# Kernel tuning notes

Measured on AMD Instinct MI355X. Metric: run time of the kernel, lower is better.

## Reference

```python
import math
import jax, jax.numpy as jnp
from jax import lax
import numpy as np

D_MODEL = 1024
BATCH = 8
SEQ = 2048
DEPTH = 2
DEC_BATCH = 128
DEC_SEQ = 4

HEAD_DIM = 128
MIX_WIDTH = D_MODEL // 2
N_HEADS = MIX_WIDTH // HEAD_DIM
N_BRANCH = 3
CONV_W = 4
D_FF = 4 * D_MODEL
CHUNK = 64
EPS = 1e-6

_SPLIT_SIZES = [MIX_WIDTH] * 4 + [N_HEADS] * 2 \
    + [MIX_WIDTH] * 4 + [N_HEADS] * 2 \
    + [MIX_WIDTH] * 4 \
    + [D_MODEL] * N_BRANCH
IN_COLS = sum(_SPLIT_SIZES)


def rmsnorm(x, w):
    xf = x.astype(jnp.float32)
    y = xf * lax.rsqrt(jnp.mean(xf * xf, -1, keepdims=True) + EPS)
    return (y * w.astype(jnp.float32)).astype(x.dtype)


def head_rms(x):
    return x * lax.rsqrt(jnp.mean(x * x, -1, keepdims=True) + EPS)


def l2n(x):
    return x * lax.rsqrt(jnp.sum(x * x, -1, keepdims=True) + EPS)


def heads(x):
    b, t, _ = x.shape
    return x.reshape(b, t, N_HEADS, HEAD_DIM).transpose(0, 2, 1, 3)


def unheads(x):
    b, h, t, d = x.shape
    return x.transpose(0, 2, 1, 3).reshape(b, t, h * d)


def to_chunks(x, c):
    b, h, t = x.shape[:3]
    x = x.reshape(b, h, t // c, c, *x.shape[3:])
    return jnp.moveaxis(x, 2, 0)


def from_chunks(y):
    y = jnp.moveaxis(y, 0, 2)
    return y.reshape(y.shape[0], y.shape[1], -1, *y.shape[4:])


def split_cols(proj):
    idx = [int(i) for i in np.cumsum(_SPLIT_SIZES)[:-1]]
    return jnp.split(proj, idx, axis=-1)


def mlstm_scan(q, k, v, i_log, f_log, C0, n0, m0):
    t_len = q.shape[2]
    c = math.gcd(t_len, CHUNK)
    causal = jnp.tril(jnp.ones((c, c), bool))

    def step(carry, inp):
        C, n, m = carry
        qc, kc, vc, ic, fc = inp
        b = jnp.cumsum(fc, -1)
        a = b + m[..., None]
        D = b[..., :, None] - b[..., None, :] + ic[..., None, :]
        D = jnp.where(causal, D, -jnp.inf)
        mt = jnp.maximum(a, jnp.max(D, -1))
        P = jnp.einsum('bhtd,bhsd->bhts', qc, kc) * jnp.exp(D - mt[..., None])
        w_st = jnp.exp(a - mt)
        num = jnp.einsum('bhts,bhsv->bhtv', P, vc) + w_st[..., None] * jnp.einsum('bhtk,bhkv->bhtv', qc, C)
        den = jnp.sum(P, -1) + w_st * jnp.einsum('bhtk,bhk->bht', qc, n)
        h = num / jnp.maximum(jnp.abs(den), jnp.exp(-mt))[..., None]
        m_new = mt[..., -1]
        ws = jnp.exp(D[..., -1, :] - m_new[..., None])
        wc = jnp.exp(a[..., -1] - m_new)
        C_new = wc[..., None, None] * C + jnp.einsum('bhs,bhsk,bhsv->bhkv', ws, kc, vc)
        n_new = wc[..., None] * n + jnp.einsum('bhs,bhsk->bhk', ws, kc)
        return (C_new, n_new, m_new), h

    xs = tuple(to_chunks(z, c) for z in (q, k, v, i_log, f_log))
    (C, n, m), h = lax.scan(step, (C0, n0, m0), xs)
    return from_chunks(h), C, n, m


def gdn_scan(q, k, v, beta, logg, S0):
    t_len = q.shape[2]
    dv = v.shape[-1]
    c = math.gcd(t_len, CHUNK)
    incl = jnp.tril(jnp.ones((c, c), bool))
    strict = jnp.tril(jnp.ones((c, c), bool), -1)
    eye = jnp.eye(c, dtype=jnp.float32)

    def step(S, inp):
        qc, kc, vc, bc, gc = inp
        G = jnp.cumsum(gc, -1)
        decay = jnp.exp(jnp.where(incl, G[..., :, None] - G[..., None, :], -jnp.inf))
        kk = jnp.einsum('bhtd,bhsd->bhts', kc, kc)
        A = eye + jnp.where(strict, bc[..., :, None] * kk * decay, 0.0)
        rhs = jnp.concatenate([bc[..., None] * vc, (bc * jnp.exp(G))[..., None] * kc], -1)
        sol = lax.linalg.triangular_solve(A, rhs, left_side=True, lower=True, unit_diagonal=True)
        u, w = sol[..., :dv], sol[..., dv:]
        v_new = u - jnp.einsum('bhtk,bhkv->bhtv', w, S)
        qk = jnp.einsum('bhtd,bhsd->bhts', qc, kc) * decay
        o = jnp.einsum('bhtk,bhkv->bhtv', qc * jnp.exp(G)[..., None], S) \
            + jnp.einsum('bhts,bhsv->bhtv', qk, v_new)
        GL = G[..., -1]
        S_new = jnp.exp(GL)[..., None, None] * S \
            + jnp.einsum('bhsk,bhsv->bhkv', kc * jnp.exp(GL[..., None] - G)[..., None], v_new)
        return S_new, o

    xs = tuple(to_chunks(z, c) for z in (q, k, v, beta, logg))
    S, o = lax.scan(step, S0, xs)
    return from_chunks(o), S


def hgrn_scan(q, k, v, f_log, S0):
    t_len = q.shape[2]
    c = math.gcd(t_len, CHUNK)
    incl = jnp.tril(jnp.ones((c, c), bool))

    def step(S, inp):
        qc, kc, vc, fc = inp
        Bc = jnp.cumsum(fc, 2)
        diff = Bc[:, :, :, None, :] - Bc[:, :, None, :, :]
        diff = jnp.where(incl[..., None], diff, -jnp.inf)
        A = jnp.einsum('bhtk,bhsk,bhtsk->bhts', qc, kc, jnp.exp(diff))
        o = jnp.einsum('bhtk,bhkv->bhtv', qc * jnp.exp(Bc), S) + jnp.einsum('bhts,bhsv->bhtv', A, vc)
        BL = Bc[:, :, -1]
        S_new = jnp.exp(BL)[..., None] * S \
            + jnp.einsum('bhsk,bhsv->bhkv', kc * jnp.exp(BL[:, :, None] - Bc), vc)
        return S_new, o

    xs = tuple(to_chunks(z, c) for z in (q, k, v, f_log))
    S, o = lax.scan(step, S0, xs)
    return from_chunks(o), S


def mixer(xn, p, st):
    f32 = jnp.float32
    t_len = xn.shape[1]
    proj = jnp.einsum('btd,dc->btc', xn, p['w_in']).astype(f32)
    (ml_q, ml_k, ml_v, ml_o, ml_i, ml_f,
     gd_q, gd_k, gd_v, gd_z, gd_b, gd_a,
     hg_q, hg_f, hg_i, hg_g,
     gate_a, gate_b, gate_c) = split_cols(proj)
    C0, n0, m0, S0_gd, conv0, S0_hg = st

    i_log = jnp.swapaxes(ml_i + p['ml_i_bias'].astype(f32), 1, 2)
    f_log = jnp.swapaxes(jax.nn.log_sigmoid(ml_f + p['ml_f_bias'].astype(f32)), 1, 2)
    h, C1, n1, m1 = mlstm_scan(heads(ml_q), heads(ml_k) * HEAD_DIM ** -0.5, heads(ml_v),
                               i_log, f_log, C0.astype(f32), n0.astype(f32), m0.astype(f32))
    y_ml = unheads(head_rms(h)) * p['ml_norm_w'].astype(f32) * jax.nn.sigmoid(ml_o)

    qkv = jnp.concatenate([gd_q, gd_k, gd_v], -1)
    buf = jnp.concatenate([conv0.astype(f32), qkv], 1)
    cw = p['gd_conv_w'].astype(f32)
    conv = sum(buf[:, j:j + t_len] * cw[j] for j in range(CONV_W))
    conv = jax.nn.silu(conv)
    conv1 = buf[:, t_len:]
    cq, ck, cv = jnp.split(conv, 3, axis=-1)
    beta = jnp.swapaxes(jax.nn.sigmoid(gd_b), 1, 2)
    logg = jnp.swapaxes(-jnp.exp(p['gd_A_log'].astype(f32))
                        * jax.nn.softplus(gd_a + p['gd_dt_bias'].astype(f32)), 1, 2)
    o_gd, S1_gd = gdn_scan(l2n(heads(cq)) * HEAD_DIM ** -0.5, l2n(heads(ck)), heads(cv),
                           beta, logg, S0_gd.astype(f32))
    y_gd = unheads(head_rms(o_gd) * p['gd_norm_w'].astype(f32)) * jax.nn.silu(gd_z)

    lb = p['hg_lb'].astype(f32)
    g_f = lb + (1.0 - lb) * jax.nn.sigmoid(hg_f)
    k_hg = (1.0 - lb) * jax.nn.sigmoid(-hg_f)
    o_hg, S1_hg = hgrn_scan(heads(jax.nn.silu(hg_q)), heads(k_hg), heads(hg_i),
                            heads(jnp.log(g_f)), S0_hg.astype(f32))
    y_hg = rmsnorm(unheads(o_hg), p['hg_norm_w']) * jax.nn.silu(hg_g)

    ys = jnp.stack([y_ml, y_gd, y_hg], 2)
    br = jnp.einsum('btnw,nwd->btnd', ys, p['w_branch'].astype(f32))
    gates = jax.nn.sigmoid(jnp.stack([gate_a, gate_b, gate_c], 2))
    merged = jnp.sum(gates * br, 2).astype(xn.dtype)
    out = jnp.einsum('btd,de->bte', merged, p['w_out'])
    return out, (C1, n1, m1, S1_gd, conv1, S1_hg)


def run_group(x, states, params):
    new = [[] for _ in range(len(states))]
    for l in range(DEPTH):
        p = {name: arr[l] for name, arr in params.items()}
        mix, st = mixer(rmsnorm(x, p['norm1_w']), p, tuple(s[l] for s in states))
        x = x + mix
        xn = rmsnorm(x, p['norm2_w'])
        hid = jnp.square(jax.nn.relu(xn @ p['w_up']))
        x = x + hid @ p['w_down']
        for lst, s in zip(new, st):
            lst.append(s)
    return x, tuple(jnp.stack(s) for s in new)


def setup_inputs(seed: int = 0) -> dict:
    key = jax.random.key(seed)
    ks = iter(jax.random.split(key, 32))

    def nrm(shape, s):
        return jax.random.normal(next(ks), shape, jnp.float32) * s

    W, H, Dh, D = MIX_WIDTH, N_HEADS, HEAD_DIM, D_MODEL
    dt = jnp.exp(jax.random.uniform(next(ks), (DEPTH, H), jnp.float32, math.log(1e-3), math.log(1e-1)))
    inp = {}
    inp['x_prompt'] = nrm((BATCH, SEQ, D), 1.0)
    inp['x_sample'] = nrm((DEC_BATCH, DEC_SEQ, D), 1.0)
    inp['state_mlstm_C'] = nrm((DEPTH, DEC_BATCH, H, Dh, Dh), 0.3)
    inp['state_mlstm_n'] = nrm((DEPTH, DEC_BATCH, H, Dh), 0.3)
    inp['state_mlstm_m'] = nrm((DEPTH, DEC_BATCH, H), 1.0)
    inp['state_gdn_S'] = nrm((DEPTH, DEC_BATCH, H, Dh, Dh), 0.3)
    inp['state_gdn_conv'] = nrm((DEPTH, DEC_BATCH, CONV_W - 1, 3 * W), 1.0)
    inp['state_hgrn_S'] = nrm((DEPTH, DEC_BATCH, H, Dh, Dh), 0.5)
    inp['norm1_w'] = 1.0 + nrm((DEPTH, D), 0.1)
    inp['w_in'] = nrm((DEPTH, D, IN_COLS), D ** -0.5)
    inp['ml_i_bias'] = nrm((DEPTH, H), 0.1)
    inp['ml_f_bias'] = jnp.linspace(3.0, 6.0, H, dtype=jnp.float32) + nrm((DEPTH, H), 0.1)
    inp['ml_norm_w'] = 1.0 + nrm((DEPTH, W), 0.1)
    inp['gd_conv_w'] = nrm((DEPTH, CONV_W, 3 * W), 0.5)
    inp['gd_A_log'] = jnp.log(jax.random.uniform(next(ks), (DEPTH, H), jnp.float32, 1.0, 16.0))
    inp['gd_dt_bias'] = dt + jnp.log(-jnp.expm1(-dt))
    inp['gd_norm_w'] = 1.0 + nrm((DEPTH, Dh), 0.1)
    inp['hg_lb_logits'] = nrm((DEPTH, W), 0.5)
    inp['hg_norm_w'] = 1.0 + nrm((DEPTH, W), 0.1)
    inp['w_branch'] = nrm((DEPTH, N_BRANCH, W, D), W ** -0.5)
    inp['w_out'] = nrm((DEPTH, D, D), D ** -0.5)
    inp['norm2_w'] = 1.0 + nrm((DEPTH, D), 0.1)
    inp['w_up'] = nrm((DEPTH, D, D_FF), D ** -0.5)
    inp['w_down'] = nrm((DEPTH, D_FF, D), 0.5 * D_FF ** -0.5)
    inp['final_norm_w'] = 1.0 + nrm((D,), 0.1)
    return inp


def reference(x_prompt, x_sample, state_mlstm_C, state_mlstm_n, state_mlstm_m, state_gdn_S,
              state_gdn_conv, state_hgrn_S, norm1_w, w_in, ml_i_bias, ml_f_bias, ml_norm_w,
              gd_conv_w, gd_A_log, gd_dt_bias, gd_norm_w, hg_lb_logits, hg_norm_w, w_branch,
              w_out, norm2_w, w_up, w_down, final_norm_w):
    f32 = jnp.float32
    sm = jax.nn.softmax(hg_lb_logits.astype(f32), axis=0)
    hg_lb = jnp.cumsum(sm, axis=0) - sm[0:1]
    params = dict(norm1_w=norm1_w, w_in=w_in, ml_i_bias=ml_i_bias, ml_f_bias=ml_f_bias,
                  ml_norm_w=ml_norm_w, gd_conv_w=gd_conv_w, gd_A_log=gd_A_log,
                  gd_dt_bias=gd_dt_bias, gd_norm_w=gd_norm_w, hg_lb=hg_lb, hg_norm_w=hg_norm_w,
                  w_branch=w_branch, w_out=w_out, norm2_w=norm2_w, w_up=w_up, w_down=w_down)

    bp = x_prompt.shape[0]
    zero_states = (jnp.zeros((DEPTH, bp, N_HEADS, HEAD_DIM, HEAD_DIM), f32),
                   jnp.zeros((DEPTH, bp, N_HEADS, HEAD_DIM), f32),
# ... rest of the reference not shown
```

## Files before the change

### kernel.hip

```cpp
#include <hip/hip_runtime.h>
#include <hip/hip_cooperative_groups.h>
#include <cstdio>
namespace cg = cooperative_groups;

typedef unsigned short u16;
using bf16x8 = __attribute__((ext_vector_type(8))) short;
using f32x4 = __attribute__((ext_vector_type(4))) float;
typedef float v2f __attribute__((ext_vector_type(2)));

#define DEVI __device__ __forceinline__

constexpr int D = 1024;
constexpr int MP = 16384, MS = 512, M = MP + MS;
constexpr int NPROJ = 6144, NPROJ_PAD = 6272;
constexpr int INC = 9232;
constexpr int DFF = 4096;
constexpr int NTHREADS = 512;
constexpr int LDS_BYTES = 132 * 1024;
constexpr int LDX = 1088, LDH = 4160, LDY = 1600, LDW1 = 1088, LDWB = 576, LDWD = 4160;

constexpr size_t OFF_Y = 0;
constexpr size_t OFF_P_MC = (size_t)M * D;
constexpr size_t OFF_P_MN = OFF_P_MC + 2ull * 8 * 4 * 128 * 128;
constexpr size_t OFF_P_MM = OFF_P_MN + 2ull * 8 * 4 * 128;
// ... 29 lines not shown

struct Params {
  const float *x_prompt, *x_sample, *st_mC, *st_mn, *st_mm, *st_gS, *st_gconv, *st_hS;
  const float *norm1_w, *w_in, *ml_i_bias, *ml_f_bias, *ml_norm_w, *gd_conv_w, *gd_A_log, *gd_dt_bias,
      *gd_norm_w, *hg_lb_logits, *hg_norm_w, *w_branch, *w_out, *norm2_w, *w_up, *w_down, *final_norm_w;
  float* out;
  unsigned char* ws;
};

DEVI u16 f2bf(float f) { unsigned u = __float_as_uint(f); return (u16)((u + 0x7fffu + ((u >> 16) & 1u)) >> 16); }
DEVI unsigned pk2(float lo, float hi) { return (unsigned)f2bf(lo) | ((unsigned)f2bf(hi) << 16); }
DEVI float bflo(unsigned u) { return __uint_as_float(u << 16); }
DEVI float bfhi(unsigned u) { return __uint_as_float(u & 0xffff0000u); }
DEVI float sigm(float x) { return 1.f / (1.f + __expf(-x)); }
DEVI float silu(float x) { return x * sigm(x); }
DEVI float softplus(float x) { return fmaxf(x, 0.f) + log1pf(__expf(-fabsf(x))); }
DEVI int otid() { int t = threadIdx.x; asm volatile("" : "+v"(t)); return t; }
DEVI float wave_sum(float v) {
#pragma unroll
  for (int o = 32; o > 0; o >>= 1) v += __shfl_xor(v, o);
  return v;
}
template <int CTRL> DEVI float dpp_f(float v) {
  return __int_as_float(__builtin_amdgcn_update_dpp(0, __float_as_int(v), CTRL, 0xf, 0xf, false));
}
DEVI float row16_sum(float v) {
  float r;
  asm("s_nop 1\n\tv_add_f32_dpp %0, %1, %1 row_ror:8 row_mask:0xf bank_mask:0xf" : "=v"(r) : "v"(v));
  asm("s_nop 1\n\tv_add_f32_dpp %0, %1, %1 row_ror:4 row_mask:0xf bank_mask:0xf" : "=v"(v) : "v"(r));
  asm("s_nop 1\n\tv_add_f32_dpp %0, %1, %1 row_ror:2 row_mask:0xf bank_mask:0xf" : "=v"(r) : "v"(v));
  asm("s_nop 1\n\tv_add_f32_dpp %0, %1, %1 row_ror:1 row_mask:0xf bank_mask:0xf" : "=v"(v) : "v"(r));
// ... 89 lines not shown
      ss += v[i].x * v[i].x + v[i].y * v[i].y + v[i].z * v[i].z + v[i].w * v[i].w;
    }
    ss = wave_sum(ss);
    const float rstd = rsqrtf(ss * (1.f / 1024.f) + 1e-6f);
#pragma unroll
    for (int i = 0; i < 4; ++i) {
      const float4 wv = ((const float4*)w)[lane + 64 * i];
      float4 o;
      o.x = v[i].x * rstd * wv.x; o.y = v[i].y * rstd * wv.y; o.z = v[i].z * rstd * wv.z; o.w = v[i].w * rstd * wv.w;
      ((float4*)xr)[lane + 64 * i] = o;
    }
  }
}

constexpr int LDS_S = 64;
template <int WMT, int WNT>
DEVI void gemm_core(const u16* __restrict__ A, int lda, const u16* __restrict__ B, int ldb, int K,
                    f32x4 (&acc)[WMT][WNT], u16* smem) {
  constexpr int BM = 64 * WMT, BN = 32 * WNT;
  constexpr int ACH = BM * 8 / NTHREADS, BCH = BN * 8 / NTHREADS;
  u16* sA = smem;
  u16* sB = smem + 2 * BM * LDS_S;
  const int tid = otid(), lane = tid & 63, w = tid >> 6, wm = w >> 1, wn = w & 1;
  const int fr = lane & 15, fq = lane >> 4;
  const int crow = tid >> 3, ckc = tid & 7;
  const int wsw = (ckc ^ (crow & 7)) * 8;
  const int rsw0 = (fq ^ (fr & 7)) * 8;
  static_assert(BCH == 2 && (ACH == 2 || ACH == 4), "chunk counts");
  uint4 pa0, pa1, pa2, pa3, pb0, pb1, qa0, qa1, qa2, qa3, qb0, qb1;
  pa2 = uint4{0, 0, 0, 0}; pa3 = pa2; qa2 = pa2; qa3 = pa2;
  const u16* Ag = A + (size_t)crow * lda + ckc * 8;
  const u16* Bg = B + (size_t)crow * ldb + ckc * 8;
  const int nk = K >> 6;
#define GLOAD(S, KO)                                                                  \
  do {                                                                                \
    S##a0 = *(const uint4*)(Ag + (KO));                                               \
    S##a1 = *(const uint4*)(Ag + (size_t)64 * lda + (KO));                            \
    if (ACH == 4) {                                                                   \
      S##a2 = *(const uint4*)(Ag + (size_t)128 * lda + (KO));                         \
      S##a3 = *(const uint4*)(Ag + (size_t)192 * lda + (KO));                         \
    }                                                                                 \
    S##b0 = *(const uint4*)(Bg + (KO));                                               \
    S##b1 = *(const uint4*)(Bg + (size_t)64 * ldb + (KO));                            \
  } while (0)
#define SSTORE(S, NB)                                                                 \
  do {                                                                                \
    u16* dA = sA + ((NB) * BM + crow) * LDS_S + wsw;                                  \
    u16* dB = sB + ((NB) * BN + crow) * LDS_S + wsw;                                  \
    *(uint4*)(dA) = S##a0;                                                            \
    *(uint4*)(dA + 64 * LDS_S) = S##a1;                                               \
    if (ACH == 4) {                                                                   \
      *(uint4*)(dA + 128 * LDS_S) = S##a2;                                            \
      *(uint4*)(dA + 192 * LDS_S) = S##a3;                                            \
    }                                                                                 \
    *(uint4*)(dB) = S##b0;                                                            \
    *(uint4*)(dB + 64 * LDS_S) = S##b1;                                               \
  } while (0)
#define LOADFR(BUF)                                                                   \
  do {                                                                                \
    const u16* cA = sA + ((BUF) * BM + wm * 16 * WMT + fr) * LDS_S;                   \
    const u16* cB = sB + ((BUF) * BN + wn * 16 * WNT + fr) * LDS_S;                   \
    _Pragma("unroll") for (int ks = 0; ks < 2; ++ks) {                                \
      const int so = rsw0 ^ (ks * 32);                                                \
      _Pragma("unroll") for (int i = 0; i < WMT; ++i) af[ks][i] = *(const bf16x8*)(cA + i * 16 * LDS_S + so);  \
      _Pragma("unroll") for (int j = 0; j < WNT; ++j) bfr[ks][j] = *(const bf16x8*)(cB + j * 16 * LDS_S + so); \
    }                                                                                 \
  } while (0)
#define MFMAS()                                                                       \
  do {                                                                                \
    _Pragma("unroll") for (int ks = 0; ks < 2; ++ks)                                  \
      _Pragma("unroll") for (int i = 0; i < WMT; ++i)                                 \
        _Pragma("unroll") for (int j = 0; j < WNT; ++j)                               \
          acc[i][j] = __builtin_amdgcn_mfma_f32_16x16x32_bf16(bfr[ks][j], af[ks][i], acc[i][j], 0, 0, 0);  \
  } while (0)
  bf16x8 af[2][WMT], bfr[2][WNT];
  GLOAD(p, 0);
  SSTORE(p, 0);
  __builtin_amdgcn_sched_barrier(0);
  GLOAD(q, 64);
  __builtin_amdgcn_sched_barrier(0);
  GLOAD(p, 128);
  __builtin_amdgcn_sched_barrier(0);
  __syncthreads();
#pragma unroll 1
  for (int kt = 0; kt < nk; kt += 2) {
    LOADFR(0);
    __builtin_amdgcn_sched_barrier(0);
    SSTORE(q, 1);
    const int k3 = (kt + 3 < nk) ? kt + 3 : nk - 1;
    GLOAD(q, k3 * 64);
    __builtin_amdgcn_sched_barrier(0);
    MFMAS();
    __builtin_amdgcn_sched_barrier(0);
    __syncthreads();
    LOADFR(1);
    __builtin_amdgcn_sched_barrier(0);
    SSTORE(p, 0);
    const int k4 = (kt + 4 < nk) ? kt + 4 : nk - 1;
    GLOAD(p, k4 * 64);
    __builtin_amdgcn_sched_barrier(0);
    MFMAS();
    __builtin_amdgcn_sched_barrier(0);
    __syncthreads();
  }
#undef GLOAD
#undef SSTORE
#undef LOADFR
#undef MFMAS
}

DEVI bool tile_map(int it, int vcu, int MT, int NT, int& mt, int& nt) {
  const int G = gridDim.x;
  const int t = it * G + vcu;
  if (t >= MT * NT) return false;
  constexpr int GM = 4;
  const int gsize = GM * NT;
  const int g = t / gsize, tl = t - g * gsize;
  int gsz = MT - g * GM;
  if (gsz > GM) gsz = GM;
  mt = g * GM + (tl % gsz);
  nt = tl / gsz;
  return true;
}

template <int WMT, int WNT>
DEVI void zero_acc(f32x4 (&acc)[WMT][WNT]) {
#pragma unroll
  for (int i = 0; i < WMT; ++i)
#pragma unroll
    for (int j = 0; j < WNT; ++j) acc[i][j] = f32x4{0.f, 0.f, 0.f, 0.f};
}


DEVI void gemm_core_big(const u16* __restrict__ A, int lda, const u16* __restrict__ B, int ldb, int K,
                        f32x4 (&acc)[4][8], u16* smem) {
  u16* sA = smem;
  u16* sB = smem + 2 * 256 * LDS_S;
  const int tid = otid(), lane = tid & 63, w = tid >> 6, wm = w >> 1, wn = w & 1;
  const int fr = lane & 15, fq = lane >> 4;
  const int crow = tid >> 3, ckc = tid & 7;
  const int wsw = (ckc ^ (crow & 7)) * 8;
  const int rsw0 = (fq ^ (fr & 7)) * 8;
  uint4 pa0, pa1, pa2, pa3, pb0, pb1, pb2, pb3;
  const u16* Ag = A + (size_t)crow * lda + ckc * 8;
  const u16* Bg = B + (size_t)crow * ldb + ckc * 8;
  const int nk = K >> 6;
#define BGLOAD(KO)                                                                    \
  do {                                                                                \
    pa0 = *(const uint4*)(Ag + (KO));                                                 \
    pa1 = *(const uint4*)(Ag + (size_t)64 * lda + (KO));                              \
    pa2 = *(const uint4*)(Ag + (size_t)128 * lda + (KO));                             \
    pa3 = *(const uint4*)(Ag + (size_t)192 * lda + (KO));                             \
    pb0 = *(const uint4*)(Bg + (KO));                                                 \
    pb1 = *(const uint4*)(Bg + (size_t)64 * ldb + (KO));                              \
    pb2 = *(const uint4*)(Bg + (size_t)128 * ldb + (KO));                             \
    pb3 = *(const uint4*)(Bg + (size_t)192 * ldb + (KO));                             \
  } while (0)
#define BSSTORE(NB)                                                                   \
  do {                                                                                \
    u16* dA = sA + ((NB) * 256 + crow) * LDS_S + wsw;                                 \
    u16* dB = sB + ((NB) * 256 + crow) * LDS_S + wsw;                                 \
    *(uint4*)(dA) = pa0;                                                              \
    *(uint4*)(dA + 64 * LDS_S) = pa1;                                                 \
    *(uint4*)(dA + 128 * LDS_S) = pa2;                                                \
    *(uint4*)(dA + 192 * LDS_S) = pa3;                                                \
    *(uint4*)(dB) = pb0;                                                              \
    *(uint4*)(dB + 64 * LDS_S) = pb1;                                                 \
    *(uint4*)(dB + 128 * LDS_S) = pb2;                                                \
    *(uint4*)(dB + 192 * LDS_S) = pb3;                                                \
  } while (0)
#define BLOADFR(BUF, KS)                                                              \
  do {                                                                                \
    const u16* cA = sA + ((BUF) * 256 + wm * 64 + fr) * LDS_S + (rsw0 ^ ((KS) * 32)); \
    const u16* cB = sB + ((BUF) * 256 + wn * 128 + fr) * LDS_S + (rsw0 ^ ((KS) * 32)); \
    _Pragma("unroll") for (int i = 0; i < 4; ++i) af[i] = *(const bf16x8*)(cA + i * 16 * LDS_S);  \
    _Pragma("unroll") for (int j = 0; j < 8; ++j) bfr[j] = *(const bf16x8*)(cB + j * 16 * LDS_S); \
  } while (0)
#define BMFMAS()                                                                      \
  do {                                                                                \
    _Pragma("unroll") for (int i = 0; i < 4; ++i)                                     \
      _Pragma("unroll") for (int j = 0; j < 8; ++j)                                   \
        acc[i][j] = __builtin_amdgcn_mfma_f32_16x16x32_bf16(bfr[j], af[i], acc[i][j], 0, 0, 0);  \
  } while (0)
#define BHALF(BUF, KNEXT)                                                             \
  do {                                                                                \
    BLOADFR(BUF, 0);                                                                  \
    __builtin_amdgcn_sched_barrier(0);                                                \
    BSSTORE((BUF) ^ 1);                                                               \
    BGLOAD((KNEXT) * 64);                                                             \
    __builtin_amdgcn_sched_barrier(0);                                                \
    BMFMAS();                                                                         \
    __builtin_amdgcn_sched_barrier(0);                                                \
    BLOADFR(BUF, 1);                                                                  \
    __builtin_amdgcn_sched_barrier(0);                                                \
    BMFMAS();                                                                         \
    __builtin_amdgcn_sched_barrier(0);                                                \
    __syncthreads();                                                                  \
  } while (0)
  bf16x8 af[4], bfr[8];
  BGLOAD(0);
  BSSTORE(0);
  __builtin_amdgcn_sched_barrier(0);
  BGLOAD(64);
  __builtin_amdgcn_sched_barrier(0);
  __syncthreads();
#pragma unroll 1
  for (int kt = 0; kt < nk; kt += 2) {
    const int k2 = (kt + 2 < nk) ? kt + 2 : nk - 1;
    BHALF(0, k2);
    const int k3 = (kt + 3 < nk) ? kt + 3 : nk - 1;
    BHALF(1, k3);
  }
#undef BGLOAD
#undef BSSTORE
#undef BLOADFR
#undef BMFMAS
#undef BHALF
}

DEVI void phase_proj(const Params& p, int l, int vcu, u16* smem) {
  const u16* xn = (const u16*)(p.ws + WS_XN);
  const u16* wt = (const u16*)(p.ws + WS_WT_IN) + (size_t)l * NPROJ_PAD * LDW1;
  u16* proj = (u16*)(p.ws + WS_PROJ);
  float* small = (float*)(p.ws + WS_SMALL);
  const int tid_ = otid(); const int lane = tid_ & 63, w = tid_ >> 6, wm = w >> 1, wn = w & 1, fr = lane & 15, fq = lane >> 4;
  constexpr int NT = 25, MT = M / 256;
  for (int it = 0; it * (int)gridDim.x < MT * NT; ++it) {
    int mt, nt;
    if (!tile_map(it, vcu, MT, NT, mt, nt)) break;
    const int m0 = mt * 256, n0 = nt * 256;
    f32x4 acc[4][8];
    zero_acc(acc);
    gemm_core_big(xn + (size_t)m0 * LDX, LDX, wt + (size_t)n0 * LDW1, LDW1, 1024, acc, smem);
#pragma unroll
    for (int i = 0; i < 4; ++i)
#pragma unroll
      for (int j = 0; j < 8; ++j) {
        const int m = m0 + wm * 64 + i * 16 + fr, n = n0 + wn * 128 + j * 16 + fq * 4;
        if (n < NPROJ) {
          uint2 o;
          o.x = pk2(acc[i][j][0], acc[i][j][1]);
          o.y = pk2(acc[i][j][2], acc[i][j][3]);
          *(uint2*)(proj + (size_t)m * NPROJ + n) = o;
        } else if (n < NPROJ + 16) {
          *(float4*)(small + (size_t)m * 16 + (n - NPROJ)) = float4{acc[i][j][0], acc[i][j][1], acc[i][j][2], acc[i][j][3]};
        }
      }
  }
}

DEVI void phase_up(const Params& p, int l, int vcu, u16* smem) {
  const u16* xn = (const u16*)(p.ws + WS_XN);
  const u16* wt = (const u16*)(p.ws + WS_WT_UP) + (size_t)l * 4096 * LDW1;
  u16* hid = (u16*)(p.ws + WS_PROJ);
  const int tid_ = otid(); const int lane = tid_ & 63, w = tid_ >> 6, wm = w >> 1, wn = w & 1, fr = lane & 15, fq = lane >> 4;
  constexpr int NT = DFF / 256, MT = M / 256;
  for (int it = 0; it * (int)gridDim.x < MT * NT; ++it) {
    int mt, nt;
    if (!tile_map(it, vcu, MT, NT, mt, nt)) break;
    const int m0 = mt * 256, n0 = nt * 256;
    f32x4 acc[4][8];
    zero_acc(acc);
    gemm_core_big(xn + (size_t)m0 * LDX, LDX, wt + (size_t)n0 * LDW1, LDW1, 1024, acc, smem);
#pragma unroll
    for (int i = 0; i < 4; ++i)
#pragma unroll
      for (int j = 0; j < 8; ++j) {
        const int m = m0 + wm * 64 + i * 16 + fr, n = n0 + wn * 128 + j * 16 + fq * 4;
        float r0 = fmaxf(acc[i][j][0], 0.f), r1 = fmaxf(acc[i][j][1], 0.f), r2 = fmaxf(acc[i][j][2], 0.f), r3 = fmaxf(acc[i][j][3], 0.f);
        uint2 o;
        o.x = pk2(r0 * r0, r1 * r1);
        o.y = pk2(r2 * r2, r3 * r3);
        *(uint2*)(hid + (size_t)m * LDH + n) = o;
      }
  }
}

DEVI void phase_merge(const Params& p, int l, int vcu, u16* smem) {
  const u16* xn = (const u16*)(p.ws + WS_XN);
  const u16* y = (const u16*)(p.ws + WS_OBUF);
  const u16* wg = (const u16*)(p.ws + WS_WT_GATE) + (size_t)l * 3072 * LDW1;
  const u16* wb = (const u16*)(p.ws + WS_WT_BR) + (size_t)l * 3 * 1024 * LDWB;
  u16* merged = (u16*)(p.ws + WS_CONV);
  const int tid_ = otid(); const int lane = tid_ & 63, w = tid_ >> 6, wm = w >> 1, wn = w & 1, fr = lane & 15, fq = lane >> 4;
  constexpr int NT = D / 128, MT = M / 128;
  for (int it = 0; it * (int)gridDim.x < MT * NT; ++it) {
    int mt, nt;
    if (!tile_map(it, vcu, MT, NT, mt, nt)) break;
    const int m0 = mt * 128, n0 = nt * 128;
    f32x4 accM[2][4];
    zero_acc(accM);
#pragma unroll 1
    for (int b = 0; b < 3; ++b) {
      f32x4 accG[2][4], accB[2][4];
      zero_acc(accG);
      zero_acc(accB);
      gemm_core<2, 4>(xn + (size_t)m0 * LDX, LDX, wg + ((size_t)b * 1024 + n0) * LDW1, LDW1, 1024, accG, smem);
      gemm_core<2, 4>(y + (size_t)m0 * LDY + b * 512, LDY, wb + ((size_t)b * 1024 + n0) * LDWB, LDWB, 512, accB, smem);
#pragma unroll
      for (int i = 0; i < 2; ++i)
#pragma unroll
        for (int j = 0; j < 4; ++j)
#pragma unroll
          for (int r = 0; r < 4; ++r) accM[i][j][r] += sigm(accG[i][j][r]) * accB[i][j][r];
    }
#pragma unroll
    for (int i = 0; i < 2; ++i)
#pragma unroll
      for (int j = 0; j < 4; ++j) {
        const int m = m0 + wm * 32 + i * 16 + fr, n = n0 + wn * 64 + j * 16 + fq * 4;
        uint2 o;
        o.x = pk2(accM[i][j][0], accM[i][j][1]);
        o.y = pk2(accM[i][j][2], accM[i][j][3]);
        *(uint2*)(merged + (size_t)m * LDX + n) = o;
      }
  }
}

DEVI void phase_resid(const u16* A, int lda, int K, const u16* wt, int ldb, const float* xin_p, const float* xin_s, float* xout, int vcu, u16* smem) {
  const int tid_ = otid(); const int lane = tid_ & 63, w = tid_ >> 6, wm = w >> 1, wn = w & 1, fr = lane & 15, fq = lane >> 4;
  constexpr int NT = D / 128, MT = M / 128;
  for (int it = 0; it * (int)gridDim.x < MT * NT; ++it) {
    int mt, nt;
    if (!tile_map(it, vcu, MT, NT, mt, nt)) break;
    const int m0 = mt * 128, n0 = nt * 128;
    f32x4 acc[2][4];
    zero_acc(acc);
    gemm_core<2, 4>(A + (size_t)m0 * lda, lda, wt + (size_t)n0 * ldb, ldb, K, acc, smem);
#pragma unroll
    for (int i = 0; i < 2; ++i)
#pragma unroll
      for (int j = 0; j < 4; ++j) {
        const int m = m0 + wm * 32 + i * 16 + fr, n = n0 + wn * 64 + j * 16 + fq * 4;
        const float* xr = (m < MP) ? xin_p + (size_t)m * D : xin_s + (size_t)(m - MP) * D;
        const float4 xv = *(const float4*)(xr + n);
        float4 o;
        o.x = xv.x + acc[i][j][0]; o.y = xv.y + acc[i][j][1]; o.z = xv.z + acc[i][j][2]; o.w = xv.w + acc[i][j][3];
        *(float4*)(xout + (size_t)m * D + n) = o;
      }
  }
}

DEVI void phase_prep(const Params& p, int l) {
  const int tid_ = otid(); const int lane = tid_ & 63, gw = blockIdx.x * 8 + (tid_ >> 6), nw = gridDim.x * 8;
  u16* proj = (u16*)(p.ws + WS_PROJ);
  u16* conv = (u16*)(p.ws + WS_CONV);
  const float* small = (const float*)(p.ws + WS_SMALL);
  float* gates = (float*)(p.ws + WS_GATES);
  constexpr int NTASK = (M / 4) * 21;
  for (int task = gw; task < NTASK; task += nw) {
    const int tg = task / 21, k = task - tg * 21;
    const int m0 = tg * 4;
    const bool samp = m0 >= MP;
    int b, t0;
// ... 495 lines not shown
  if (threadIdx.x < 2) bst[threadIdx.x] = 0u;
  __syncthreads();
  XcdBarrier xbar; xbar.bar = (unsigned*)(p.ws + WS_BAR); xbar.x = xb_xcc_id(); xbar.st = bst;
  if (threadIdx.x == 0) bst[2] = xb_add(&xbar.bar[XB_XCNT(xbar.x)], 1u);
  phase_wprep(p, smf);
  phase_norm(p.x_prompt, p.x_sample, p.norm1_w, xn);
  grid.sync();
  if (threadIdx.x == 0) {
    const unsigned per = gridDim.x >> 3;
    bool ok = (gridDim.x & 7u) == 0u && xbar.x < 8u;
    for (unsigned j = 0; j < 8; ++j) ok = ok && (xb_ld(&xbar.bar[XB_XCNT(j)]) == per);
    const unsigned rank = bst[2];
    bst[3] = (ok && rank < per) ? xbar.x * per + rank : (blockIdx.x & 7u) * per + (blockIdx.x >> 3);
  }
  __syncthreads();
  const int vcu = (int)bst[3];
#pragma unroll 1
  for (int l = 0; l < 2; ++l) {
    phase_proj(p, l, vcu, smh);
    xcd_barrier(xbar);
    phase_prep(p, l);
    xcd_barrier(xbar);
    phase_scan(p, l, smf);
    xcd_barrier(xbar);
    phase_post(p, l);
    xcd_barrier(xbar);
    phase_merge(p, l, vcu, smh);
    xcd_barrier(xbar);
    if (l == 0)
      phase_resid((const u16*)(p.ws + WS_CONV), LDX, 1024, (const u16*)(p.ws + WS_WT_OUT), LDW1, p.x_prompt, p.x_sample, x, vcu, smh);
    else
// ... 47 lines not shown
```

Measured before the change: 4.145 ms.

## Prefetch next tile's K-slices across GEMM calls and rotate K start per tile

The GEMM cores now take the current and the next operand descriptors and issue the first global loads of the next tile (or the next sub-GEMM in merge) during the tail of the current one, so the pipeline stays primed across tile boundaries. Each tile's K loop starts at a tile-dependent offset to spread concurrent accesses across memory channels. The resid phase switches its prompt rows to 256x256 big tiles, and the big GEMM splits its B-fragment loads into two halves to cut register pressure. Smaller tweaks are also included: sigmoid gates packed to bf16 across the branch GEMM, a cheaper softplus, and readfirstlane on vcu. In exchange the code is more complex, holds more live registers, and rounds the gates to bf16, which may affect precision.

```diff
diff --git a/kernel.hip b/kernel.hip
--- a/kernel.hip
+++ b/kernel.hip
@@ -67,7 +67,7 @@
 DEVI float bfhi(unsigned u) { return __uint_as_float(u & 0xffff0000u); }
 DEVI float sigm(float x) { return 1.f / (1.f + __expf(-x)); }
 DEVI float silu(float x) { return x * sigm(x); }
-DEVI float softplus(float x) { return fmaxf(x, 0.f) + log1pf(__expf(-fabsf(x))); }
+DEVI float softplus(float x) { return fmaxf(x, 0.f) + __logf(1.f + __expf(-fabsf(x))); }
 DEVI int otid() { int t = threadIdx.x; asm volatile("" : "+v"(t)); return t; }
 DEVI float wave_sum(float v) {
 #pragma unroll
@@ -187,11 +187,40 @@
 }
 
 constexpr int LDS_S = 64;
+
+struct GemmOp { const u16* A; const u16* B; int lda, ldb, K, koff; };
+
+DEVI bool tile_map(int it, int vcu, int MT, int NT, int& mt, int& nt) {
+  const int G = gridDim.x;
+  const int t = it * G + vcu;
+  if (t >= MT * NT) return false;
+  constexpr int GM = 4;
+  const int gsize = GM * NT;
+  const int g = t / gsize, tl = t - g * gsize;
+  int gsz = MT - g * GM;
+  if (gsz > GM) gsz = GM;
+  mt = g * GM + (tl % gsz);
+  nt = tl / gsz;
+  return true;
+}
+DEVI int koff_of(int mt, int nt) { return (nt & 7) + 2 * (mt & 3); }
+
 template <int WMT, int WNT>
-DEVI void gemm_core(const u16* __restrict__ A, int lda, const u16* __restrict__ B, int ldb, int K,
-                    f32x4 (&acc)[WMT][WNT], u16* smem) {
+DEVI void zero_acc(f32x4 (&acc)[WMT][WNT]) {
+#pragma unroll
+  for (int i = 0; i < WMT; ++i)
+#pragma unroll
+    for (int j = 0; j < WNT; ++j) acc[i][j] = f32x4{0.f, 0.f, 0.f, 0.f};
+}
+
+#define PF_PARAMS uint4 &pa0, uint4 &pa1, uint4 &pa2, uint4 &pa3, uint4 &pb0, uint4 &pb1, uint4 &qa0, uint4 &qa1, uint4 &qa2, uint4 &qa3, uint4 &qb0, uint4 &qb1
+#define PF_ARGS pa0, pa1, pa2, pa3, pb0, pb1, qa0, qa1, qa2, qa3, qb0, qb1
+#define PF_DECL uint4 pa0 = uint4{0, 0, 0, 0}, pa1 = pa0, pa2 = pa0, pa3 = pa0, pb0 = pa0, pb1 = pa0, qa0 = pa0, qa1 = pa0, qa2 = pa0, qa3 = pa0, qb0 = pa0, qb1 = pa0
+template <int WMT, int WNT>
+DEVI void gemm_core(const GemmOp cur, const GemmOp nxt, bool primed, PF_PARAMS, f32x4 (&acc)[WMT][WNT], u16* smem) {
   constexpr int BM = 64 * WMT, BN = 32 * WNT;
   constexpr int ACH = BM * 8 / NTHREADS, BCH = BN * 8 / NTHREADS;
+  static_assert(BCH == 2 && (ACH == 2 || ACH == 4), "chunk counts");
   u16* sA = smem;
   u16* sB = smem + 2 * BM * LDS_S;
   const int tid = otid(), lane = tid & 63, w = tid >> 6, wm = w >> 1, wn = w & 1;
@@ -199,35 +228,34 @@
   const int crow = tid >> 3, ckc = tid & 7;
   const int wsw = (ckc ^ (crow & 7)) * 8;
   const int rsw0 = (fq ^ (fr & 7)) * 8;
-  static_assert(BCH == 2 && (ACH == 2 || ACH == 4), "chunk counts");
-  uint4 pa0, pa1, pa2, pa3, pb0, pb1, qa0, qa1, qa2, qa3, qb0, qb1;
-  pa2 = uint4{0, 0, 0, 0}; pa3 = pa2; qa2 = pa2; qa3 = pa2;
-  const u16* Ag = A + (size_t)crow * lda + ckc * 8;
-  const u16* Bg = B + (size_t)crow * ldb + ckc * 8;
-  const int nk = K >> 6;
-#define GLOAD(S, KO)                                                                  \
+  const u16* Ag = cur.A + (size_t)crow * cur.lda + ckc * 8;
+  const u16* Bg = cur.B + (size_t)crow * cur.ldb + ckc * 8;
+  const int nk = cur.K >> 6, km = nk - 1, kmn = (nxt.K >> 6) - 1;
+#define GLOADX(S, AP, BP, LA, LB, KO)                                                 \
   do {                                                                                \
-    S##a0 = *(const uint4*)(Ag + (KO));                                               \
-    S##a1 = *(const uint4*)(Ag + (size_t)64 * lda + (KO));                            \
+    S##a0 = *(const uint4*)((AP) + (KO));                                           \
+    S##a1 = *(const uint4*)((AP) + (size_t)64 * (LA) + (KO));                       \
     if (ACH == 4) {                                                                   \
-      S##a2 = *(const uint4*)(Ag + (size_t)128 * lda + (KO));                         \
-      S##a3 = *(const uint4*)(Ag + (size_t)192 * lda + (KO));                         \
+      S##a2 = *(const uint4*)((AP) + (size_t)128 * (LA) + (KO));                    \
+      S##a3 = *(const uint4*)((AP) + (size_t)192 * (LA) + (KO));                    \
     }                                                                                 \
-    S##b0 = *(const uint4*)(Bg + (KO));                                               \
-    S##b1 = *(const uint4*)(Bg + (size_t)64 * ldb + (KO));                            \
+    S##b0 = *(const uint4*)((BP) + (KO));                                           \
+    S##b1 = *(const uint4*)((BP) + (size_t)64 * (LB) + (KO));                       \
   } while (0)
+#define GLOADC(S, T) GLOADX(S, Ag, Bg, cur.lda, cur.ldb, ((((T) + cur.koff) & km) * 64))
+#define GLOADN(S, T) GLOADX(S, An, Bn, nxt.lda, nxt.ldb, ((((T) + nxt.koff) & kmn) * 64))
 #define SSTORE(S, NB)                                                                 \
   do {                                                                                \
     u16* dA = sA + ((NB) * BM + crow) * LDS_S + wsw;                                  \
     u16* dB = sB + ((NB) * BN + crow) * LDS_S + wsw;                                  \
-    *(uint4*)(dA) = S##a0;                                                            \
-    *(uint4*)(dA + 64 * LDS_S) = S##a1;                                               \
+    *(uint4*)(dA) = S##a0;                                                          \
+    *(uint4*)(dA + 64 * LDS_S) = S##a1;                                             \
     if (ACH == 4) {                                                                   \
-      *(uint4*)(dA + 128 * LDS_S) = S##a2;                                            \
-      *(uint4*)(dA + 192 * LDS_S) = S##a3;                                            \
+      *(uint4*)(dA + 128 * LDS_S) = S##a2;                                          \
+      *(uint4*)(dA + 192 * LDS_S) = S##a3;                                          \
     }                                                                                 \
-    *(uint4*)(dB) = S##b0;                                                            \
-    *(uint4*)(dB + 64 * LDS_S) = S##b1;                                               \
+    *(uint4*)(dB) = S##b0;                                                          \
+    *(uint4*)(dB + 64 * LDS_S) = S##b1;                                             \
   } while (0)
 #define LOADFR(BUF)                                                                   \
   do {                                                                                \
@@ -246,67 +274,52 @@
         _Pragma("unroll") for (int j = 0; j < WNT; ++j)                               \
           acc[i][j] = __builtin_amdgcn_mfma_f32_16x16x32_bf16(bfr[ks][j], af[ks][i], acc[i][j], 0, 0, 0);  \
   } while (0)
+#define HALF(BUF, SS, LOADSTMT)                                                       \
+  do {                                                                                \
+    LOADFR(BUF);                                                                      \
+    __builtin_amdgcn_sched_barrier(0);                                                \
+    SSTORE(SS, (BUF) ^ 1);                                                            \
+    LOADSTMT;                                                                         \
+    __builtin_amdgcn_sched_barrier(0);                                                \
+    MFMAS();                                                                          \
+    __builtin_amdgcn_sched_barrier(0);                                                \
+    __syncthreads();                                                                  \
+  } while (0)
   bf16x8 af[2][WMT], bfr[2][WNT];
-  GLOAD(p, 0);
-  SSTORE(p, 0);
-  __builtin_amdgcn_sched_barrier(0);
-  GLOAD(q, 64);
-  __builtin_amdgcn_sched_barrier(0);
-  GLOAD(p, 128);
-  __builtin_amdgcn_sched_barrier(0);
-  __syncthreads();
-#pragma unroll 1
-  for (int kt = 0; kt < nk; kt += 2) {
-    LOADFR(0);
+  if (!primed) {
+    GLOADC(p, 0);
+    SSTORE(p, 0);
     __builtin_amdgcn_sched_barrier(0);
-    SSTORE(q, 1);
-    const int k3 = (kt + 3 < nk) ? kt + 3 : nk - 1;
-    GLOAD(q, k3 * 64);
+    GLOADC(q, 1);
     __builtin_amdgcn_sched_barrier(0);
-    MFMAS();
+    GLOADC(p, 2);
     __builtin_amdgcn_sched_barrier(0);
     __syncthreads();
-    LOADFR(1);
-    __builtin_amdgcn_sched_barrier(0);
-    SSTORE(p, 0);
-    const int k4 = (kt + 4 < nk) ? kt + 4 : nk - 1;
-    GLOAD(p, k4 * 64);
-    __builtin_amdgcn_sched_barrier(0);
-    MFMAS();
-    __builtin_amdgcn_sched_barrier(0);
-    __syncthreads();
-  }
-#undef GLOAD
+  }
+#pragma unroll 1
+  for (int kt = 0; kt + 4 < nk; kt += 2) {
+    HALF(0, q, GLOADC(q, kt + 3));
+    HALF(1, p, GLOADC(p, kt + 4));
+  }
+  HALF(0, q, GLOADC(q, nk - 1));
+  const u16* An = nxt.A + (size_t)crow * nxt.lda + ckc * 8;
+  const u16* Bn = nxt.B + (size_t)crow * nxt.ldb + ckc * 8;
+  HALF(1, p, GLOADN(p, 0));
+  HALF(0, q, GLOADN(q, 1));
+  HALF(1, p, GLOADN(p, 2));
+#undef GLOADX
+#undef GLOADC
+#undef GLOADN
 #undef SSTORE
 #undef LOADFR
 #undef MFMAS
-}
-
-DEVI bool tile_map(int it, int vcu, int MT, int NT, int& mt, int& nt) {
-  const int G = gridDim.x;
-  const int t = it * G + vcu;
-  if (t >= MT * NT) return false;
-  constexpr int GM = 4;
-  const int gsize = GM * NT;
-  const int g = t / gsize, tl = t - g * gsize;
-  int gsz = MT - g * GM;
-  if (gsz > GM) gsz = GM;
-  mt = g * GM + (tl % gsz);
-  nt = tl / gsz;
-  return true;
-}
-
-template <int WMT, int WNT>
-DEVI void zero_acc(f32x4 (&acc)[WMT][WNT]) {
-#pragma unroll
-  for (int i = 0; i < WMT; ++i)
-#pragma unroll
-    for (int j = 0; j < WNT; ++j) acc[i][j] = f32x4{0.f, 0.f, 0.f, 0.f};
-}
-
-
-DEVI void gemm_core_big(const u16* __restrict__ A, int lda, const u16* __restrict__ B, int ldb, int K,
-                        f32x4 (&acc)[4][8], u16* smem) {
+#undef HALF
+}
+
+#define PFB_PARAMS uint4 &pa0, uint4 &pa1, uint4 &pa2, uint4 &pa3, uint4 &pb0, uint4 &pb1, uint4 &pb2, uint4 &pb3
+#define PFB_ARGS pa0, pa1, pa2, pa3, pb0, pb1, pb2, pb3
+#define PFB_DECL uint4 pa0 = uint4{0, 0, 0, 0}, pa1 = pa0, pa2 = pa0, pa3 = pa0, pb0 = pa0, pb1 = pa0, pb2 = pa0, pb3 = pa0
+DEVI void gemm_core_big(const GemmOp cur, const GemmOp nxt, bool primed, PFB_PARAMS, f32x4 (&acc)[4][8], u16* smem) {
   u16* sA = smem;
   u16* sB = smem + 2 * 256 * LDS_S;
   const int tid = otid(), lane = tid & 63, w = tid >> 6, wm = w >> 1, wn = w & 1;
@@ -314,79 +327,100 @@
   const int crow = tid >> 3, ckc = tid & 7;
   const int wsw = (ckc ^ (crow & 7)) * 8;
   const int rsw0 = (fq ^ (fr & 7)) * 8;
-  uint4 pa0, pa1, pa2, pa3, pb0, pb1, pb2, pb3;
-  const u16* Ag = A + (size_t)crow * lda + ckc * 8;
-  const u16* Bg = B + (size_t)crow * ldb + ckc * 8;
-  const int nk = K >> 6;
-#define BGLOAD(KO)                                                                    \
+  const u16* Ag = cur.A + (size_t)crow * cur.lda + ckc * 8;
+  const u16* Bg = cur.B + (size_t)crow * cur.ldb + ckc * 8;
+  const int nk = cur.K >> 6, km = nk - 1, kmn = (nxt.K >> 6) - 1;
+#define BGLOADX(AP, BP, LA, LB, KO)                                                   \
   do {                                                                                \
-    pa0 = *(const uint4*)(Ag + (KO));                                                 \
-    pa1 = *(const uint4*)(Ag + (size_t)64 * lda + (KO));                              \
-    pa2 = *(const uint4*)(Ag + (size_t)128 * lda + (KO));                             \
-    pa3 = *(const uint4*)(Ag + (size_t)192 * lda + (KO));                             \
-    pb0 = *(const uint4*)(Bg + (KO));                                                 \
-    pb1 = *(const uint4*)(Bg + (size_t)64 * ldb + (KO));                              \
-    pb2 = *(const uint4*)(Bg + (size_t)128 * ldb + (KO));                             \
-    pb3 = *(const uint4*)(Bg + (size_t)192 * ldb + (KO));                             \
+    pa0 = *(const uint4*)((AP) + (KO));                                             \
+    pa1 = *(const uint4*)((AP) + (size_t)64 * (LA) + (KO));                         \
+    pa2 = *(const uint4*)((AP) + (size_t)128 * (LA) + (KO));                        \
+    pa3 = *(const uint4*)((AP) + (size_t)192 * (LA) + (KO));                        \
+    pb0 = *(const uint4*)((BP) + (KO));                                             \
+    pb1 = *(const uint4*)((BP) + (size_t)64 * (LB) + (KO));                         \
+    pb2 = *(const uint4*)((BP) + (size_t)128 * (LB) + (KO));                        \
+    pb3 = *(const uint4*)((BP) + (size_t)192 * (LB) + (KO));                        \
   } while (0)
+#define BGLOADC(T) BGLOADX(Ag, Bg, cur.lda, cur.ldb, ((((T) + cur.koff) & km) * 64))
+#define BGLOADN(T) BGLOADX(An, Bn, nxt.lda, nxt.ldb, ((((T) + nxt.koff) & kmn) * 64))
 #define BSSTORE(NB)                                                                   \
   do {                                                                                \
     u16* dA = sA + ((NB) * 256 + crow) * LDS_S + wsw;                                 \
     u16* dB = sB + ((NB) * 256 + crow) * LDS_S + wsw;                                 \
-    *(uint4*)(dA) = pa0;                                                              \
-    *(uint4*)(dA + 64 * LDS_S) = pa1;                                                 \
-    *(uint4*)(dA + 128 * LDS_S) = pa2;                                                \
-    *(uint4*)(dA + 192 * LDS_S) = pa3;                                                \
-    *(uint4*)(dB) = pb0;                                                              \
-    *(uint4*)(dB + 64 * LDS_S) = pb1;                                                 \
-    *(uint4*)(dB + 128 * LDS_S) = pb2;                                                \
-    *(uint4*)(dB + 192 * LDS_S) = pb3;                                                \
+    *(uint4*)(dA) = pa0;                                                            \
+    *(uint4*)(dA + 64 * LDS_S) = pa1;                                               \
+    *(uint4*)(dA + 128 * LDS_S) = pa2;                                              \
+    *(uint4*)(dA + 192 * LDS_S) = pa3;                                              \
+    *(uint4*)(dB) = pb0;                                                            \
+    *(uint4*)(dB + 64 * LDS_S) = pb1;                                               \
+    *(uint4*)(dB + 128 * LDS_S) = pb2;                                              \
+    *(uint4*)(dB + 192 * LDS_S) = pb3;                                              \
   } while (0)
 #define BLOADFR(BUF, KS)                                                              \
   do {                                                                                \
     const u16* cA = sA + ((BUF) * 256 + wm * 64 + fr) * LDS_S + (rsw0 ^ ((KS) * 32)); \
     const u16* cB = sB + ((BUF) * 256 + wn * 128 + fr) * LDS_S + (rsw0 ^ ((KS) * 32)); \
     _Pragma("unroll") for (int i = 0; i < 4; ++i) af[i] = *(const bf16x8*)(cA + i * 16 * LDS_S);  \
-    _Pragma("unroll") for (int j = 0; j < 8; ++j) bfr[j] = *(const bf16x8*)(cB + j * 16 * LDS_S); \
+    _Pragma("unroll") for (int j = 0; j < 4; ++j) bfr[j] = *(const bf16x8*)(cB + j * 16 * LDS_S); \
   } while (0)
-#define BMFMAS()                                                                      \
+#define BLOADB2(BUF, KS)                                                              \
+  do {                                                                                \
+    const u16* cB = sB + ((BUF) * 256 + wn * 128 + 64 + fr) * LDS_S + (rsw0 ^ ((KS) * 32)); \
+    _Pragma("unroll") for (int j = 0; j < 4; ++j) bfr[j] = *(const bf16x8*)(cB + j * 16 * LDS_S); \
+  } while (0)
+#define BMFMAS(JO)                                                                    \
   do {                                                                                \
     _Pragma("unroll") for (int i = 0; i < 4; ++i)                                     \
-      _Pragma("unroll") for (int j = 0; j < 8; ++j)                                   \
-        acc[i][j] = __builtin_amdgcn_mfma_f32_16x16x32_bf16(bfr[j], af[i], acc[i][j], 0, 0, 0);  \
+      _Pragma("unroll") for (int j = 0; j < 4; ++j)                                   \
+        acc[i][(JO) + j] = __builtin_amdgcn_mfma_f32_16x16x32_bf16(bfr[j], af[i], acc[i][(JO) + j], 0, 0, 0);  \
   } while (0)
-#define BHALF(BUF, KNEXT)                                                             \
+#define BHALF(BUF, LOADSTMT)                                                          \
   do {                                                                                \
     BLOADFR(BUF, 0);                                                                  \
     __builtin_amdgcn_sched_barrier(0);                                                \
     BSSTORE((BUF) ^ 1);                                                               \
-    BGLOAD((KNEXT) * 64);                                                             \
+    LOADSTMT;                                                                         \
     __builtin_amdgcn_sched_barrier(0);                                                \
-    BMFMAS();                                                                         \
+    BMFMAS(0);                                                                        \
+    __builtin_amdgcn_sched_barrier(0);                                                \
+    BLOADB2(BUF, 0);                                                                  \
+    __builtin_amdgcn_sched_barrier(0);                                                \
+    BMFMAS(4);                                                                        \
     __builtin_amdgcn_sched_barrier(0);                                                \
     BLOADFR(BUF, 1);                                                                  \
     __builtin_amdgcn_sched_barrier(0);                                                \
-    BMFMAS();                                                                         \
+    BMFMAS(0);                                                                        \
+    __builtin_amdgcn_sched_barrier(0);                                                \
+    BLOADB2(BUF, 1);                                                                  \
+    __builtin_amdgcn_sched_barrier(0);                                                \
+    BMFMAS(4);                                                                        \
     __builtin_amdgcn_sched_barrier(0);                                                \
     __syncthreads();                                                                  \
   } while (0)
-  bf16x8 af[4], bfr[8];
-  BGLOAD(0);
-  BSSTORE(0);
-  __builtin_amdgcn_sched_barrier(0);
-  BGLOAD(64);
-  __builtin_amdgcn_sched_barrier(0);
-  __syncthreads();
+  bf16x8 af[4], bfr[4];
+  if (!primed) {
+    BGLOADC(0);
+    BSSTORE(0);
+    __builtin_amdgcn_sched_barrier(0);
+    BGLOADC(1);
+    __builtin_amdgcn_sched_barrier(0);
+    __syncthreads();
+  }
 #pragma unroll 1
-  for (int kt = 0; kt < nk; kt += 2) {
-    const int k2 = (kt + 2 < nk) ? kt + 2 : nk - 1;
-    BHALF(0, k2);
-    const int k3 = (kt + 3 < nk) ? kt + 3 : nk - 1;
-    BHALF(1, k3);
-  }
-#undef BGLOAD
+  for (int kt = 0; kt + 2 < nk; kt += 2) {
+    BHALF(0, BGLOADC(kt + 2));
+    BHALF(1, BGLOADC(kt + 3));
+  }
+  const u16* An = nxt.A + (size_t)crow * nxt.lda + ckc * 8;
+  const u16* Bn = nxt.B + (size_t)crow * nxt.ldb + ckc * 8;
+  BHALF(0, BGLOADN(0));
+  BHALF(1, BGLOADN(1));
+#undef BGLOADX
+#undef BGLOADC
+#undef BGLOADN
 #undef BSSTORE
 #undef BLOADFR
+#undef BLOADB2
 #undef BMFMAS
 #undef BHALF
 }
@@ -398,13 +432,19 @@
   float* small = (float*)(p.ws + WS_SMALL);
   const int tid_ = otid(); const int lane = tid_ & 63, w = tid_ >> 6, wm = w >> 1, wn = w & 1, fr = lane & 15, fq = lane >> 4;
   constexpr int NT = 25, MT = M / 256;
-  for (int it = 0; it * (int)gridDim.x < MT * NT; ++it) {
-    int mt, nt;
-    if (!tile_map(it, vcu, MT, NT, mt, nt)) break;
+  PFB_DECL;
+  int mt, nt;
+  bool have = tile_map(0, vcu, MT, NT, mt, nt);
+  for (int it = 0; have; ++it) {
     const int m0 = mt * 256, n0 = nt * 256;
+    const GemmOp cur{xn + (size_t)m0 * LDX, wt + (size_t)n0 * LDW1, LDX, LDW1, 1024, koff_of(mt, nt)};
+    int mtn, ntn;
+    const bool haven = tile_map(it + 1, vcu, MT, NT, mtn, ntn);
+    GemmOp nxt = cur;
+    if (haven) { nxt.A = xn + (size_t)(mtn * 256) * LDX; nxt.B = wt + (size_t)(ntn * 256) * LDW1; nxt.koff = koff_of(mtn, ntn); }
     f32x4 acc[4][8];
     zero_acc(acc);
-    gemm_core_big(xn + (size_t)m0 * LDX, LDX, wt + (size_t)n0 * LDW1, LDW1, 1024, acc, smem);
+    gemm_core_big(cur, nxt, it > 0, PFB_ARGS, acc, smem);
 #pragma unroll
     for (int i = 0; i < 4; ++i)
 #pragma unroll
@@ -419,6 +459,7 @@
           *(float4*)(small + (size_t)m * 16 + (n - NPROJ)) = float4{acc[i][j][0], acc[i][j][1], acc[i][j][2], acc[i][j][3]};
         }
       }
+    have = haven; mt = mtn; nt = ntn;
   }
 }
 
@@ -428,13 +469,19 @@
   u16* hid = (u16*)(p.ws + WS_PROJ);
   const int tid_ = otid(); const int lane = tid_ & 63, w = tid_ >> 6, wm = w >> 1, wn = w & 1, fr = lane & 15, fq = lane >> 4;
   constexpr int NT = DFF / 256, MT = M / 256;
-  for (int it = 0; it * (int)gridDim.x < MT * NT; ++it) {
-    int mt, nt;
-    if (!tile_map(it, vcu, MT, NT, mt, nt)) break;
+  PFB_DECL;
+  int mt, nt;
+  bool have = tile_map(0, vcu, MT, NT, mt, nt);
+  for (int it = 0; have; ++it) {
     const int m0 = mt * 256, n0 = nt * 256;
+    const GemmOp cur{xn + (size_t)m0 * LDX, wt + (size_t)n0 * LDW1, LDX, LDW1, 1024, koff_of(mt, nt)};
+    int mtn, ntn;
+    const bool haven = tile_map(it + 1, vcu, MT, NT, mtn, ntn);
+    GemmOp nxt = cur;
+    if (haven) { nxt.A = xn + (size_t)(mtn * 256) * LDX; nxt.B = wt + (size_t)(ntn * 256) * LDW1; nxt.koff = koff_of(mtn, ntn); }
     f32x4 acc[4][8];
     zero_acc(acc);
-    gemm_core_big(xn + (size_t)m0 * LDX, LDX, wt + (size_t)n0 * LDW1, LDW1, 1024, acc, smem);
+    gemm_core_big(cur, nxt, it > 0, PFB_ARGS, acc, smem);
 #pragma unroll
     for (int i = 0; i < 4; ++i)
 #pragma unroll
@@ -446,6 +493,7 @@
         o.y = pk2(r2 * r2, r3 * r3);
         *(uint2*)(hid + (size_t)m * LDH + n) = o;
       }
+    have = haven; mt = mtn; nt = ntn;
   }
 }
 
@@ -457,25 +505,50 @@
   u16* merged = (u16*)(p.ws + WS_CONV);
   const int tid_ = otid(); const int lane = tid_ & 63, w = tid_ >> 6, wm = w >> 1, wn = w & 1, fr = lane & 15, fq = lane >> 4;
   constexpr int NT = D / 128, MT = M / 128;
-  for (int it = 0; it * (int)gridDim.x < MT * NT; ++it) {
-    int mt, nt;
-    if (!tile_map(it, vcu, MT, NT, mt, nt)) break;
+  PF_DECL;
+  int mt, nt;
+  bool have = tile_map(0, vcu, MT, NT, mt, nt);
+  for (int it = 0; have; ++it) {
     const int m0 = mt * 128, n0 = nt * 128;
+    const int ko = koff_of(mt, nt);
+    int mtn, ntn;
+    const bool haven = tile_map(it + 1, vcu, MT, NT, mtn, ntn);
     f32x4 accM[2][4];
     zero_acc(accM);
 #pragma unroll 1
     for (int b = 0; b < 3; ++b) {
       f32x4 accG[2][4], accB[2][4];
       zero_acc(accG);
+      const GemmOp gate{xn + (size_t)m0 * LDX, wg + ((size_t)b * 1024 + n0) * LDW1, LDX, LDW1, 1024, ko};
+      const GemmOp br{y + (size_t)m0 * LDY + b * 512, wb + ((size_t)b * 1024 + n0) * LDWB, LDY, LDWB, 512, ko};
+      GemmOp after = gate;
+      if (b < 2) {
+        after.B = wg + ((size_t)(b + 1) * 1024 + n0) * LDW1;
+      } else if (haven) {
+        after.A = xn + (size_t)(mtn * 128) * LDX;
+        after.B = wg + (size_t)(ntn * 128) * LDW1;
+        after.koff = koff_of(mtn, ntn);
+      }
+      gemm_core<2, 4>(gate, br, (it > 0) || (b > 0), PF_ARGS, accG, smem);
+      unsigned gpk[2][4][2];
+#pragma unroll
+      for (int i = 0; i < 2; ++i)
+#pragma unroll
+        for (int j = 0; j < 4; ++j) {
+          gpk[i][j][0] = pk2(sigm(accG[i][j][0]), sigm(accG[i][j][1]));
+          gpk[i][j][1] = pk2(sigm(accG[i][j][2]), sigm(accG[i][j][3]));
+        }
       zero_acc(accB);
-      gemm_core<2, 4>(xn + (size_t)m0 * LDX, LDX, wg + ((size_t)b * 1024 + n0) * LDW1, LDW1, 1024, accG, smem);
-      gemm_core<2, 4>(y + (size_t)m0 * LDY + b * 512, LDY, wb + ((size_t)b * 1024 + n0) * LDWB, LDWB, 512, accB, smem);
+      gemm_core<2, 4>(br, after, true, PF_ARGS, accB, smem);
 #pragma unroll
       for (int i = 0; i < 2; ++i)
 #pragma unroll
-        for (int j = 0; j < 4; ++j)
-#pragma unroll
-          for (int r = 0; r < 4; ++r) accM[i][j][r] += sigm(accG[i][j][r]) * accB[i][j][r];
+        for (int j = 0; j < 4; ++j) {
+          accM[i][j][0] += bflo(gpk[i][j][0]) * accB[i][j][0];
+          accM[i][j][1] += bfhi(gpk[i][j][0]) * accB[i][j][1];
+          accM[i][j][2] += bflo(gpk[i][j][1]) * accB[i][j][2];
+          accM[i][j][3] += bfhi(gpk[i][j][1]) * accB[i][j][3];
+        }
     }
 #pragma unroll
     for (int i = 0; i < 2; ++i)
@@ -487,30 +560,55 @@
         o.y = pk2(accM[i][j][2], accM[i][j][3]);
         *(uint2*)(merged + (size_t)m * LDX + n) = o;
       }
+    have = haven; mt = mtn; nt = ntn;
   }
 }
 
 DEVI void phase_resid(const u16* A, int lda, int K, const u16* wt, int ldb, const float* xin_p, const float* xin_s, float* xout, int vcu, u16* smem) {
   const int tid_ = otid(); const int lane = tid_ & 63, w = tid_ >> 6, wm = w >> 1, wn = w & 1, fr = lane & 15, fq = lane >> 4;
-  constexpr int NT = D / 128, MT = M / 128;
-  for (int it = 0; it * (int)gridDim.x < MT * NT; ++it) {
+  for (int t = vcu; t < 256; t += gridDim.x) {
+    PFB_DECL;
     int mt, nt;
-    if (!tile_map(it, vcu, MT, NT, mt, nt)) break;
-    const int m0 = mt * 128, n0 = nt * 128;
-    f32x4 acc[2][4];
+    tile_map(0, t, 64, 4, mt, nt);
+    const int m0 = mt * 256, n0 = nt * 256;
+    const GemmOp cur{A + (size_t)m0 * lda, wt + (size_t)n0 * ldb, lda, ldb, K, koff_of(mt, nt)};
+    f32x4 acc[4][8];
     zero_acc(acc);
-    gemm_core<2, 4>(A + (size_t)m0 * lda, lda, wt + (size_t)n0 * ldb, ldb, K, acc, smem);
-#pragma unroll
-    for (int i = 0; i < 2; ++i)
-#pragma unroll
-      for (int j = 0; j < 4; ++j) {
-        const int m = m0 + wm * 32 + i * 16 + fr, n = n0 + wn * 64 + j * 16 + fq * 4;
-        const float* xr = (m < MP) ? xin_p + (size_t)m * D : xin_s + (size_t)(m - MP) * D;
-        const float4 xv = *(const float4*)(xr + n);
+    gemm_core_big(cur, cur, false, PFB_ARGS, acc, smem);
+#pragma unroll
+    for (int i = 0; i < 4; ++i)
+#pragma unroll
+      for (int j = 0; j < 8; ++j) {
+        const int m = m0 + wm * 64 + i * 16 + fr, n = n0 + wn * 128 + j * 16 + fq * 4;
+        const float4 xv = *(const float4*)(xin_p + (size_t)m * D + n);
         float4 o;
         o.x = xv.x + acc[i][j][0]; o.y = xv.y + acc[i][j][1]; o.z = xv.z + acc[i][j][2]; o.w = xv.w + acc[i][j][3];
         *(float4*)(xout + (size_t)m * D + n) = o;
-      }
+        if ((j & 1) == 1) __builtin_amdgcn_sched_barrier(0);
+      }
+  }
+  {
+    PF_DECL;
+    bool first = true;
+    for (int t = vcu; t < 32; t += gridDim.x) {
+      const int mt = (MP / 128) + (t >> 3), nt = t & 7;
+      const int m0 = mt * 128, n0 = nt * 128;
+      const GemmOp cur{A + (size_t)m0 * lda, wt + (size_t)n0 * ldb, lda, ldb, K, koff_of(mt, nt)};
+      f32x4 acc[2][4];
+      zero_acc(acc);
+      gemm_core<2, 4>(cur, cur, !first, PF_ARGS, acc, smem);
+      first = false;
+#pragma unroll
+      for (int i = 0; i < 2; ++i)
+#pragma unroll
+        for (int j = 0; j < 4; ++j) {
+          const int m = m0 + wm * 32 + i * 16 + fr, n = n0 + wn * 64 + j * 16 + fq * 4;
+          const float4 xv = *(const float4*)(xin_s + (size_t)(m - MP) * D + n);
+          float4 o;
+          o.x = xv.x + acc[i][j][0]; o.y = xv.y + acc[i][j][1]; o.z = xv.z + acc[i][j][2]; o.w = xv.w + acc[i][j][3];
+          *(float4*)(xout + (size_t)m * D + n) = o;
+        }
+    }
   }
 }
 
@@ -1036,7 +1134,7 @@
     bst[3] = (ok && rank < per) ? xbar.x * per + rank : (blockIdx.x & 7u) * per + (blockIdx.x >> 3);
   }
   __syncthreads();
-  const int vcu = (int)bst[3];
+  const int vcu = __builtin_amdgcn_readfirstlane((int)bst[3]);
 #pragma unroll 1
   for (int l = 0; l < 2; ++l) {
     phase_proj(p, l, vcu, smh);
```

After: 3.977 ms. -4.1%, faster.
